# Optimization experiments

Measured on AMD Instinct MI355X. Metric: run time of the kernel, lower is better.

Reference implementation:

```python
import math
import jax
import jax.numpy as jnp
from jax import lax
import numpy as np

D_MODEL = 2048
BATCH = 4
SEQ = 2048
DEPTH = 2

CTX_LEN = 256
GRID_W = 64
EPS = 1e-6
N_BRANCH = 3

POOL_WINDOWS = (2, 4, 8, 16)
POOL_WIDTH = D_MODEL // 2
POOL_GROUP = POOL_WIDTH // len(POOL_WINDOWS)

DIFF_HEADS = 8
DIFF_HEAD_DIM = 64
DIFF_VDIM = 2 * DIFF_HEAD_DIM
DIFF_WIDTH = DIFF_HEADS * DIFF_VDIM
ROPE_THETA = 10000.0
Q_BLOCK = 128

GLA_HEADS = 4
GLA_DV = D_MODEL // 2 // GLA_HEADS
GLA_DK = GLA_DV // 2
GLA_KW = GLA_HEADS * GLA_DK
GLA_VW = GLA_HEADS * GLA_DV
GLA_RANK = 16
GLA_NORMALIZER = 16.0
GLA_CHUNK = 64

IN_SIZES = (POOL_WIDTH, POOL_WIDTH,
            DIFF_WIDTH, DIFF_WIDTH, DIFF_WIDTH, DIFF_WIDTH,
            GLA_KW, GLA_KW, GLA_VW, GLA_VW,
            GLA_RANK, GLA_RANK,
            N_BRANCH * D_MODEL)
D_IN = sum(IN_SIZES)


def split_in(z):
    idx = np.cumsum(IN_SIZES)[:-1].tolist()
    return jnp.split(z, idx, axis=-1)


def rms_norm(x, gain):
    xf = x.astype(jnp.float32)
    y = xf * lax.rsqrt(jnp.mean(xf * xf, axis=-1, keepdims=True) + EPS)
    return (y * gain.astype(jnp.float32)).astype(x.dtype)


def axial_rope(rows, cols):
    n_freq = DIFF_HEAD_DIM // 4
    inv = ROPE_THETA ** (-jnp.arange(n_freq, dtype=jnp.float32) / n_freq)
    ang = jnp.concatenate([rows.astype(jnp.float32)[:, None] * inv,
                           cols.astype(jnp.float32)[:, None] * inv], axis=-1)
    return jnp.cos(ang), jnp.sin(ang)


def apply_rope(t, cos, sin):
    half = DIFF_HEAD_DIM // 2
    tf = t.astype(jnp.float32)
    t1, t2 = tf[..., :half], tf[..., half:]
    cs = cos[None, :, None, None, :]
    sn = sin[None, :, None, None, :]
    return jnp.concatenate([t1 * cs - t2 * sn, t2 * cs + t1 * sn], axis=-1).astype(t.dtype)


def pool_mix(u, w_grp, scale):
    B, L, _ = u.shape
    uf = u.astype(jnp.float32)
    cs = jnp.concatenate([jnp.zeros_like(uf[:, :1]), jnp.cumsum(uf, axis=1)], axis=1)
    t = jnp.arange(L)
    groups = []
    for gi, w in enumerate(POOL_WINDOWS):
        sl = slice(gi * POOL_GROUP, (gi + 1) * POOL_GROUP)
        hi = jnp.clip(t + w // 2, 0, L)
        lo = jnp.clip(t - w // 2, 0, L)
        cnt = (hi - lo).astype(jnp.float32)[None, :, None]
        mean = (cs[:, hi, sl] - cs[:, lo, sl]) / cnt
        groups.append(mean - uf[:, :, sl])
    d = jnp.stack(groups, axis=2)
    y = jnp.einsum('blgc,gcd->blgd', d, w_grp.astype(jnp.float32)).reshape(B, L, POOL_WIDTH)
    return (y * scale.astype(jnp.float32)).astype(u.dtype)


def diff_attend(q, k, v, lam):
    s = jnp.einsum('bqhjd,bkhjd->bhjqk', q, k).astype(jnp.float32) * DIFF_HEAD_DIM ** -0.5
    p = jax.nn.softmax(s, axis=-1)
    a = p[:, :, 0] - lam * p[:, :, 1]
    return jnp.einsum('bhqk,bkhe->bqhe', a.astype(v.dtype), v)


def diff_post(o, subln, lambda_init):
    B, L = o.shape[:2]
    return (rms_norm(o, subln) * (1.0 - lambda_init)).reshape(B, L, DIFF_WIDTH)


def gla_log_decay(lr, w2, b):
    return jax.nn.log_sigmoid((lr @ w2 + b).astype(jnp.float32)) / GLA_NORMALIZER


def gla_chunk_scan(q, k, v, g, s0):
    B, L, H, _ = q.shape
    n = L // GLA_CHUNK
    C = GLA_CHUNK

    def chunks(t):
        return jnp.moveaxis(t.reshape(B, n, C, H, t.shape[-1]), 1, 0)

    lower = jnp.tril(jnp.ones((C, C), dtype=bool))[None, :, :, None, None]

    def step(s, inp):
        qc, kc, vc, gc = inp
        b = jnp.cumsum(gc, axis=1)
        o = jnp.einsum('bthk,bhkv->bthv', qc * jnp.exp(b), s)
        rel = jnp.exp(jnp.where(lower, b[:, :, None] - b[:, None], -jnp.inf))
        att = jnp.einsum('bthk,btshk,bshk->bhts', qc, rel, kc)
        o = o + jnp.einsum('bhts,bshv->bthv', att, vc)
        b_last = b[:, -1]
        s = s * jnp.exp(b_last)[..., None] + jnp.einsum(
            'bshk,bshv->bhkv', kc * jnp.exp(b_last[:, None] - b), vc)
        return s, o

    s, o = lax.scan(step, s0, (chunks(q), chunks(k), chunks(v), chunks(g)))
    return jnp.moveaxis(o, 0, 1).reshape(B, L, H, v.shape[-1]), s


def gla_final_state(k, v, g):
    b = jnp.cumsum(g, axis=1)
    return jnp.einsum('blhk,blhv->bhkv', k * jnp.exp(b[:, -1:] - b), v)


def gla_post(o, gain, gate):
    B, L = o.shape[:2]
    return rms_norm(o, gain).reshape(B, L, GLA_VW).astype(gate.dtype) * jax.nn.silu(gate)


def flip(t):
    return jnp.flip(t, axis=1)


def merge_branches(pool_o, diff_o, gla_o, mg, wbp, wbd, wbg, w_out):
    gp, gd, gg = jnp.split(jax.nn.sigmoid(mg), N_BRANCH, axis=-1)
    y = gp * (pool_o @ wbp) + gd * (diff_o @ wbd) + gg * (gla_o @ wbg)
    return y @ w_out


def hybrid_layer(x, ctx, c, c_ctx, cos, sin, norm_g, w_ada, b_ada, w_in, pool_w, pool_scale,
                 q_norm, k_norm, lam_q1, lam_k1, lam_q2, lam_k2, subln,
                 wgf, bgf, wgb, bgb, gla_norm, wbp, wbd, wbg, w_out,
                 lambda_init, need_ctx_out):
    B, L, _ = x.shape
    Lc = ctx.shape[1]
    shift, scale, gate = jnp.split(jax.nn.silu(c) @ w_ada + b_ada, 3, axis=-1)
    shift_c, scale_c, gate_c = jnp.split(jax.nn.silu(c_ctx) @ w_ada + b_ada, 3, axis=-1)
    h = rms_norm(x, norm_g) * (1.0 + scale[:, None]) + shift[:, None]
    hc = rms_norm(ctx, norm_g) * (1.0 + scale_c) + shift_c
    (pu, pg, dq, dk, dv, dg, gq, gk, gv, gg, glf, glb, mg) = split_in(h @ w_in)
    (pu_c, pg_c, dq_c, dk_c, dv_c, dg_c, gq_c, gk_c, gv_c, gg_c, glf_c, glb_c, mg_c) = split_in(hc @ w_in)

    pool_l = pool_mix(pu, pool_w, pool_scale) * jax.nn.silu(pg)

    def qk_heads(t, gain):
        return rms_norm(t.reshape(t.shape[0], t.shape[1], DIFF_HEADS, 2, DIFF_HEAD_DIM), gain)

    lam = (jnp.exp(jnp.sum(lam_q1.astype(jnp.float32) * lam_k1.astype(jnp.float32)))
           - jnp.exp(jnp.sum(lam_q2.astype(jnp.float32) * lam_k2.astype(jnp.float32)))
           + lambda_init)
    q_l = apply_rope(qk_heads(dq, q_norm), cos, sin)
    k_l = apply_rope(qk_heads(dk, k_norm), cos, sin)
    v_l = dv.reshape(B, L, DIFF_HEADS, DIFF_VDIM)
    k_c = qk_heads(dk_c, k_norm)
    v_c = dv_c.reshape(B, Lc, DIFF_HEADS, DIFF_VDIM)
    k_all = jnp.concatenate([k_c, k_l], axis=1)
    v_all = jnp.concatenate([v_c, v_l], axis=1)
    nb = L // Q_BLOCK
    qb = jnp.swapaxes(q_l.reshape(B, nb, Q_BLOCK, DIFF_HEADS, 2, DIFF_HEAD_DIM), 0, 1)
    o_l = lax.map(lambda qq: diff_attend(qq, k_all, v_all, lam), qb)
    o_l = jnp.swapaxes(o_l, 0, 1).reshape(B, L, DIFF_HEADS, DIFF_VDIM)
    diff_l = diff_post(o_l, subln, lambda_init) * jax.nn.silu(dg)

    def gla_inputs(tq, tk, tv, tlf, tlb):
        n = tq.shape[1]
        q_ = (tq.astype(jnp.float32) * GLA_DK ** -0.5).reshape(B, n, GLA_HEADS, GLA_DK)
        k_ = tk.astype(jnp.float32).reshape(B, n, GLA_HEADS, GLA_DK)
        v_ = tv.astype(jnp.float32).reshape(B, n, GLA_HEADS, GLA_DV)
        gf_ = gla_log_decay(tlf, wgf, bgf).reshape(B, n, GLA_HEADS, GLA_DK)
        gb_ = gla_log_decay(tlb, wgb, bgb).reshape(B, n, GLA_HEADS, GLA_DK)
        return q_, k_, v_, gf_, gb_

    ql, kl, vl, gfl, gbl = gla_inputs(gq, gk, gv, glf, glb)
    qc, kc, vc, gfc, gbc = gla_inputs(gq_c, gk_c, gv_c, glf_c, glb_c)
    s0 = jnp.zeros((B, GLA_HEADS, GLA_DK, GLA_DV), jnp.float32)
    if need_ctx_out:
        oc_f, s_f = gla_chunk_scan(qc, kc, vc, gfc, s0)
        oc_b, s_b = gla_chunk_scan(flip(qc), flip(kc), flip(vc), flip(gbc), s0)
        gla_c = gla_post(oc_f + flip(oc_b), gla_norm, gg_c)
    else:
        s_f = gla_final_state(kc, vc, gfc)
        s_b = gla_final_state(flip(kc), flip(vc), flip(gbc))
    ol_f, _ = gla_chunk_scan(ql, kl, vl, gfl, s_f)
    ol_b, _ = gla_chunk_scan(flip(ql), flip(kl), flip(vl), flip(gbl), s_b)
    gla_l = gla_post(ol_f + flip(ol_b), gla_norm, gg)

    x_new = x + gate[:, None] * merge_branches(pool_l, diff_l, gla_l, mg, wbp, wbd, wbg, w_out)
    if need_ctx_out:
        pool_c = pool_mix(pu_c, pool_w, pool_scale) * jax.nn.silu(pg_c)
        q_c = qk_heads(dq_c, q_norm)
        o_c = diff_attend(q_c, k_c, v_c, lam)
        diff_c = diff_post(o_c, subln, lambda_init) * jax.nn.silu(dg_c)
        ctx_new = ctx + gate_c * merge_branches(pool_c, diff_c, gla_c, mg_c, wbp, wbd, wbg, w_out)
    else:
        ctx_new = ctx
    return x_new, ctx_new


def setup_inputs(seed: int = 0) -> dict:
    key = jax.random.key(seed)
    ks = jax.random.split(key, 32)
    D = D_MODEL
    NL = DEPTH

    def nrm(k, shape, s):
        return jax.random.normal(k, shape, jnp.float32) * s

    return {
        "x": nrm(ks[0], (BATCH, SEQ, D), 1.0),
        "c": nrm(ks[1], (BATCH, D), 1.0),
        "ctx": nrm(ks[2], (BATCH, CTX_LEN, D), 1.0),
        "c_ctx": nrm(ks[3], (D,), 1.0),
        "norm_g": 1.0 + nrm(ks[4], (NL, D), 0.02),
        "w_ada": nrm(ks[5], (NL, D, 3 * D), 0.5 * D ** -0.5),
        "b_ada": nrm(ks[6], (NL, 3 * D), 0.01),
        "w_in": nrm(ks[7], (NL, D, D_IN), D ** -0.5),
        "pool_w": nrm(ks[8], (NL, len(POOL_WINDOWS), POOL_GROUP, POOL_GROUP), POOL_GROUP ** -0.5),
        "pool_scale": 1.0 + nrm(ks[9], (NL, POOL_WIDTH), 0.02),
        "diff_q_norm": 1.0 + nrm(ks[10], (NL, DIFF_HEAD_DIM), 0.02),
        "diff_k_norm": 1.0 + nrm(ks[11], (NL, DIFF_HEAD_DIM), 0.02),
        "diff_lam_q1": nrm(ks[12], (NL, DIFF_HEAD_DIM), 0.1),
        "diff_lam_k1": nrm(ks[13], (NL, DIFF_HEAD_DIM), 0.1),
        "diff_lam_q2": nrm(ks[14], (NL, DIFF_HEAD_DIM), 0.1),
        "diff_lam_k2": nrm(ks[15], (NL, DIFF_HEAD_DIM), 0.1),
        "diff_subln": 1.0 + nrm(ks[16], (NL, DIFF_VDIM), 0.02),
        "gla_w_gate_f": nrm(ks[17], (NL, GLA_RANK, GLA_KW), GLA_RANK ** -0.5),
        "gla_b_gate_f": nrm(ks[18], (NL, GLA_KW), 0.01),
        "gla_w_gate_b": nrm(ks[19], (NL, GLA_RANK, GLA_KW), GLA_RANK ** -0.5),
        "gla_b_gate_b": nrm(ks[20], (NL, GLA_KW), 0.01),
        "gla_norm": 1.0 + nrm(ks[21], (NL, GLA_DV), 0.02),
        "w_branch_pool": nrm(ks[22], (NL, POOL_WIDTH, D), POOL_WIDTH ** -0.5),
        "w_branch_diff": nrm(ks[23], (NL, DIFF_WIDTH, D), DIFF_WIDTH ** -0.5),
        "w_branch_gla": nrm(ks[24], (NL, GLA_VW, D), GLA_VW ** -0.5),
        "w_out": nrm(ks[25], (NL, D, D), D ** -0.5),
    }


def reference(x, c, ctx, c_ctx, norm_g, w_ada, b_ada, w_in, pool_w, pool_scale,
              diff_q_norm, diff_k_norm, diff_lam_q1, diff_lam_k1, diff_lam_q2, diff_lam_k2,
              diff_subln, gla_w_gate_f, gla_b_gate_f, gla_w_gate_b, gla_b_gate_b, gla_norm,
              w_branch_pool, w_branch_diff, w_branch_gla, w_out):
    L = x.shape[1]
# ... rest of the reference not shown
```

## Files before the change

### kernel.hip

```cpp
#include <hip/hip_runtime.h>
#include <hip/hip_cooperative_groups.h>
#include <cstdio>
#include <cstdint>
namespace cg = cooperative_groups;

#ifndef MK_N_LAUNCHES
#define MK_N_LAUNCHES 1
#endif

#define LAS __attribute__((address_space(3)))
typedef unsigned short bf16_t;
typedef short bf16x8 __attribute__((ext_vector_type(8)));
typedef float f32x4 __attribute__((ext_vector_type(4)));
typedef float f32x16 __attribute__((ext_vector_type(16)));
typedef unsigned u32x4 __attribute__((ext_vector_type(4)));
typedef unsigned u32x2 __attribute__((ext_vector_type(2)));

constexpr int DM = 2048, NB = 4, SEQ = 2048, LC = 256, ML = NB * SEQ, MC = NB * LC, MT = ML + MC;
constexpr int DIN = 15392, NZ = 15616;
constexpr int ZC_PU = 0, ZC_PG = 1024, ZC_DQ = 2048, ZC_DK = 3072, ZC_DV = 4096, ZC_DG = 5120, ZC_GQ = 6144, ZC_GK = 6656, ZC_GV = 7168, ZC_GG = 8192, ZC_LR = 9216, ZC_MG = 9472;
constexpr int LK = LC + SEQ;
constexpr float EPS = 1e-6f, LOG2E = 1.4426950408889634f;
constexpr int NPH = 15;

// ... 636 lines not shown
#pragma unroll
                    for (int e = 0; e < 16; ++e) y[e] *= 0.125f * LOG2E;
                    dst = isctx ? qnc + (((size_t)(b * 8 + h) * 2 + j) * LC + t) * 64 + 16 * m : qn + (((size_t)(b * 8 + h) * 2 + j) * SEQ + t) * 64 + 16 * m;
                } else dst = kn + (((size_t)(b * 8 + h) * 2 + j) * LK + (isctx ? t : LC + t)) * 64 + 16 * m;
                u32x4 w0, w1;
                w0.x = cvt_pk_bf16(y[0], y[1]); w0.y = cvt_pk_bf16(y[2], y[3]); w0.z = cvt_pk_bf16(y[4], y[5]); w0.w = cvt_pk_bf16(y[6], y[7]);
                w1.x = cvt_pk_bf16(y[8], y[9]); w1.y = cvt_pk_bf16(y[10], y[11]); w1.z = cvt_pk_bf16(y[12], y[13]); w1.w = cvt_pk_bf16(y[14], y[15]);
                *(u32x4*)dst = w0; *(u32x4*)(dst + 8) = w1;
            }
        }
    }
}

constexpr int GL_Q = 0, GL_K = 17408, GL_KH = 34816, GL_VT = 53248, GL_ATT = 57856, GL_ST = 67072;
__device__ __forceinline__ void gla_unit(const Args& a, int l, LAS unsigned char* lds, int item) {
    const int tid = opaque_tid(), lane = tid & 63, w = __builtin_amdgcn_readfirstlane(tid >> 6);
    const int vs = item & 7, dir = (item >> 3) & 1, h = (item >> 4) & 3, b = item >> 6;
    const bool need_ctx = (l == 0);
    unsigned char* ws = opaque_ptr(a.ws);
    const bf16_t* z = (const bf16_t*)(ws + OFF_Z);
    const bf16_t* gq = (const bf16_t*)(ws + OFF_GQ + dir * SZ_G) + h * 128;
    const bf16_t* gk = (const bf16_t*)(ws + OFF_GK + dir * SZ_G) + h * 128;
    const bf16_t* gh = (const bf16_t*)(ws + OFF_GH + dir * SZ_G) + (size_t)h * 128 * 64;
    const float* dec = (const float*)(ws + OFF_DEC) + (size_t)dir * 144 * 512 + h * 128;
    bf16_t* od = (bf16_t*)(ws + OFF_OF + (size_t)dir * MT * 1024 * 2) + h * 256 + vs * 32;
    const bf16_t* gvt = (const bf16_t*)(ws + OFF_GVT) + (size_t)(h * 256 + vs * 32) * 64;
    const int fr = lane & 15, fq = lane >> 4;
    f32x4 sacc[2] = {(f32x4){0.f, 0.f, 0.f, 0.f}, (f32x4){0.f, 0.f, 0.f, 0.f}};
    for (int i = tid; i < 32 * 136 / 2; i += 512) ((LAS unsigned*)(lds + GL_ST))[i] = 0u;
    u32x4 rqA[2], rkA[2], rhA[2], rvA, rqB[2], rkB[2], rhB[2], rvB; float rdecA, rdecB;
    auto rowbase = [&](int s) -> int { if (s < 4) { const int ci = dir == 0 ? s : 3 - s; return ML + b * LC + 64 * ci; } const int ci = dir == 0 ? s - 4 : 35 - s; return b * SEQ + 64 * ci; };
#define GLA_LOADA(s) do { const int _rb = rowbase(s); _Pragma("unroll") for (int _i = 0; _i < 2; ++_i) { const int _idx = tid + 512 * _i, _r = _idx >> 4, _c = (_idx & 15) * 8; const size_t _o = (size_t)(_rb + _r) * 512 + _c; \
        rqA[_i] = *(const u32x4*)(gq + _o); rkA[_i] = *(const u32x4*)(gk + _o); rhA[_i] = *(const u32x4*)(gh + ((size_t)(_rb >> 6) * 512 + (_idx >> 3)) * 64 + (_idx & 7) * 8); } \
        if (tid < 256) rvA = *(const u32x4*)(gvt + ((size_t)(_rb >> 6) * 1024 + (tid >> 3)) * 64 + (tid & 7) * 8); \
        rdecA = dec[(size_t)(_rb >> 6) * 512 + 16 * w + fr]; } while (0)
#define GLA_LOADB(s) do { const int _rb = rowbase(s); _Pragma("unroll") for (int _i = 0; _i < 2; ++_i) { const int _idx = tid + 512 * _i, _r = _idx >> 4, _c = (_idx & 15) * 8; const size_t _o = (size_t)(_rb + _r) * 512 + _c; \
        rqB[_i] = *(const u32x4*)(gq + _o); rkB[_i] = *(const u32x4*)(gk + _o); rhB[_i] = *(const u32x4*)(gh + ((size_t)(_rb >> 6) * 512 + (_idx >> 3)) * 64 + (_idx & 7) * 8); } \
        if (tid < 256) rvB = *(const u32x4*)(gvt + ((size_t)(_rb >> 6) * 1024 + (tid >> 3)) * 64 + (tid & 7) * 8); \
        rdecB = dec[(size_t)(_rb >> 6) * 512 + 16 * w + fr]; } while (0)
    GLA_LOADA(0); GLA_LOADB(1);
    for (int s0_ = 0; s0_ < 36; s0_ += 2) {
      { const int s = s0_;
        const int rb = rowbase(s);
        const float dk = rdecA;
#pragma unroll
        for (int i = 0; i < 2; ++i) { const int idx = tid + 512 * i, r = idx >> 4, c = (idx & 15) * 8;
            *(LAS u32x4*)(lds + GL_Q + r * 272 + c * 2) = rqA[i]; *(LAS u32x4*)(lds + GL_K + r * 272 + c * 2) = rkA[i];
            const int s0 = (idx & 7) * 8, p1 = (s0 & 32) + 8 * ((s0 & 15) >> 2) + 4 * ((s0 >> 4) & 1);
            *(LAS u32x2*)(lds + GL_KH + (idx >> 3) * 144 + p1 * 2) = (u32x2){rhA[i].x, rhA[i].y}; *(LAS u32x2*)(lds + GL_KH + (idx >> 3) * 144 + (p1 + 8) * 2) = (u32x2){rhA[i].z, rhA[i].w}; }
        if (tid < 256) { const int s0 = (tid & 7) * 8, p1 = (s0 & 32) + 8 * ((s0 & 15) >> 2) + 4 * ((s0 >> 4) & 1);
            *(LAS u32x2*)(lds + GL_VT + (tid >> 3) * 144 + p1 * 2) = (u32x2){rvA.x, rvA.y}; *(LAS u32x2*)(lds + GL_VT + (tid >> 3) * 144 + (p1 + 8) * 2) = (u32x2){rvA.z, rvA.w}; }
        __syncthreads();
        if (s + 2 < 36) GLA_LOADA(s + 2);
        const int tt = w >> 1, vt = w & 1;
        bf16x8 pb[2];
        {
            f32x4 at[4];
#pragma unroll
            for (int st = 0; st < 4; ++st) { f32x4 acc = (f32x4){0.f, 0.f, 0.f, 0.f};
#pragma unroll
                for (int kk = 0; kk < 4; ++kk) { const bf16x8 af = *(const LAS bf16x8*)(lds + GL_K + (16 * st + fr) * 272 + (32 * kk + 8 * fq) * 2);
                    const bf16x8 bfr = *(const LAS bf16x8*)(lds + GL_Q + (16 * tt + fr) * 272 + (32 * kk + 8 * fq) * 2);
                    acc = __builtin_amdgcn_mfma_f32_16x16x32_bf16(af, bfr, acc, 0, 0, 0); }
#pragma unroll
                for (int j = 0; j < 4; ++j) { const int sc = 16 * st + 4 * fq + j, t = 16 * tt + fr; const bool keep = dir == 0 ? (sc <= t) : (sc >= t); acc[j] = keep ? acc[j] : 0.f; }
                at[st] = acc; }
#pragma unroll
            for (int p = 0; p < 2; ++p) { u32x4 pw; pw.x = cvt_pk_bf16(at[2 * p][0], at[2 * p][1]); pw.y = cvt_pk_bf16(at[2 * p][2], at[2 * p][3]);
                pw.z = cvt_pk_bf16(at[2 * p + 1][0], at[2 * p + 1][1]); pw.w = cvt_pk_bf16(at[2 * p + 1][2], at[2 * p + 1][3]); pb[p] = __builtin_bit_cast(bf16x8, pw); }
        }
        {
            f32x4 acc = (f32x4){0.f, 0.f, 0.f, 0.f};
#pragma unroll
            for (int kk = 0; kk < 4; ++kk) { const bf16x8 af = *(const LAS bf16x8*)(lds + GL_ST + (16 * vt + fr) * 272 + (32 * kk + 8 * fq) * 2);
                const bf16x8 bfr = *(const LAS bf16x8*)(lds + GL_Q + (16 * tt + fr) * 272 + (32 * kk + 8 * fq) * 2);
                acc = __builtin_amdgcn_mfma_f32_16x16x32_bf16(af, bfr, acc, 0, 0, 0); }
#pragma unroll
            for (int p = 0; p < 2; ++p) { const bf16x8 af = *(const LAS bf16x8*)(lds + GL_VT + (16 * vt + fr) * 144 + (32 * p + 8 * fq) * 2);
                acc = __builtin_amdgcn_mfma_f32_16x16x32_bf16(af, pb[p], acc, 0, 0, 0); }
            if (s >= 4 || need_ctx) { u32x2 wv; wv.x = cvt_pk_bf16(acc[0], acc[1]); wv.y = cvt_pk_bf16(acc[2], acc[3]);
                *(u32x2*)(od + (size_t)(rb + 16 * tt + fr) * 1024 + 16 * vt + 4 * fq) = wv; }
        }
#pragma unroll
        for (int vt2 = 0; vt2 < 2; ++vt2) { f32x4 acc = sacc[vt2] * dk;
#pragma unroll
            for (int kk = 0; kk < 2; ++kk) { const bf16x8 af = *(const LAS bf16x8*)(lds + GL_VT + (16 * vt2 + fr) * 144 + (32 * kk + 8 * fq) * 2);
                const bf16x8 bfr = *(const LAS bf16x8*)(lds + GL_KH + (16 * w + fr) * 144 + (32 * kk + 8 * fq) * 2);
                acc = __builtin_amdgcn_mfma_f32_16x16x32_bf16(af, bfr, acc, 0, 0, 0); }
            sacc[vt2] = acc; }
        __syncthreads();
#pragma unroll
        for (int vt = 0; vt < 2; ++vt)
#pragma unroll
            for (int j = 0; j < 4; ++j) *(LAS bf16_t*)(lds + GL_ST + (16 * vt + 4 * fq + j) * 272 + (16 * w + fr) * 2) = f2bf(sacc[vt][j]);
      }
      { const int s = s0_ + 1;
        const int rb = rowbase(s);
        const float dk = rdecB;
#pragma unroll
        for (int i = 0; i < 2; ++i) { const int idx = tid + 512 * i, r = idx >> 4, c = (idx & 15) * 8;
            *(LAS u32x4*)(lds + GL_Q + r * 272 + c * 2) = rqB[i]; *(LAS u32x4*)(lds + GL_K + r * 272 + c * 2) = rkB[i];
            const int s0 = (idx & 7) * 8, p1 = (s0 & 32) + 8 * ((s0 & 15) >> 2) + 4 * ((s0 >> 4) & 1);
            *(LAS u32x2*)(lds + GL_KH + (idx >> 3) * 144 + p1 * 2) = (u32x2){rhB[i].x, rhB[i].y}; *(LAS u32x2*)(lds + GL_KH + (idx >> 3) * 144 + (p1 + 8) * 2) = (u32x2){rhB[i].z, rhB[i].w}; }
        if (tid < 256) { const int s0 = (tid & 7) * 8, p1 = (s0 & 32) + 8 * ((s0 & 15) >> 2) + 4 * ((s0 >> 4) & 1);
            *(LAS u32x2*)(lds + GL_VT + (tid >> 3) * 144 + p1 * 2) = (u32x2){rvB.x, rvB.y}; *(LAS u32x2*)(lds + GL_VT + (tid >> 3) * 144 + (p1 + 8) * 2) = (u32x2){rvB.z, rvB.w}; }
        __syncthreads();
        if (s + 2 < 36) GLA_LOADB(s + 2);
        const int tt = w >> 1, vt = w & 1;
        bf16x8 pb[2];
        {
            f32x4 at[4];
#pragma unroll
            for (int st = 0; st < 4; ++st) { f32x4 acc = (f32x4){0.f, 0.f, 0.f, 0.f};
#pragma unroll
                for (int kk = 0; kk < 4; ++kk) { const bf16x8 af = *(const LAS bf16x8*)(lds + GL_K + (16 * st + fr) * 272 + (32 * kk + 8 * fq) * 2);
                    const bf16x8 bfr = *(const LAS bf16x8*)(lds + GL_Q + (16 * tt + fr) * 272 + (32 * kk + 8 * fq) * 2);
                    acc = __builtin_amdgcn_mfma_f32_16x16x32_bf16(af, bfr, acc, 0, 0, 0); }
#pragma unroll
                for (int j = 0; j < 4; ++j) { const int sc = 16 * st + 4 * fq + j, t = 16 * tt + fr; const bool keep = dir == 0 ? (sc <= t) : (sc >= t); acc[j] = keep ? acc[j] : 0.f; }
                at[st] = acc; }
#pragma unroll
            for (int p = 0; p < 2; ++p) { u32x4 pw; pw.x = cvt_pk_bf16(at[2 * p][0], at[2 * p][1]); pw.y = cvt_pk_bf16(at[2 * p][2], at[2 * p][3]);
                pw.z = cvt_pk_bf16(at[2 * p + 1][0], at[2 * p + 1][1]); pw.w = cvt_pk_bf16(at[2 * p + 1][2], at[2 * p + 1][3]); pb[p] = __builtin_bit_cast(bf16x8, pw); }
        }
        {
            f32x4 acc = (f32x4){0.f, 0.f, 0.f, 0.f};
#pragma unroll
            for (int kk = 0; kk < 4; ++kk) { const bf16x8 af = *(const LAS bf16x8*)(lds + GL_ST + (16 * vt + fr) * 272 + (32 * kk + 8 * fq) * 2);
                const bf16x8 bfr = *(const LAS bf16x8*)(lds + GL_Q + (16 * tt + fr) * 272 + (32 * kk + 8 * fq) * 2);
                acc = __builtin_amdgcn_mfma_f32_16x16x32_bf16(af, bfr, acc, 0, 0, 0); }
#pragma unroll
            for (int p = 0; p < 2; ++p) { const bf16x8 af = *(const LAS bf16x8*)(lds + GL_VT + (16 * vt + fr) * 144 + (32 * p + 8 * fq) * 2);
                acc = __builtin_amdgcn_mfma_f32_16x16x32_bf16(af, pb[p], acc, 0, 0, 0); }
            if (s >= 4 || need_ctx) { u32x2 wv; wv.x = cvt_pk_bf16(acc[0], acc[1]); wv.y = cvt_pk_bf16(acc[2], acc[3]);
                *(u32x2*)(od + (size_t)(rb + 16 * tt + fr) * 1024 + 16 * vt + 4 * fq) = wv; }
        }
#pragma unroll
        for (int vt2 = 0; vt2 < 2; ++vt2) { f32x4 acc = sacc[vt2] * dk;
#pragma unroll
            for (int kk = 0; kk < 2; ++kk) { const bf16x8 af = *(const LAS bf16x8*)(lds + GL_VT + (16 * vt2 + fr) * 144 + (32 * kk + 8 * fq) * 2);
                const bf16x8 bfr = *(const LAS bf16x8*)(lds + GL_KH + (16 * w + fr) * 144 + (32 * kk + 8 * fq) * 2);
                acc = __builtin_amdgcn_mfma_f32_16x16x32_bf16(af, bfr, acc, 0, 0, 0); }
            sacc[vt2] = acc; }
        __syncthreads();
#pragma unroll
        for (int vt = 0; vt < 2; ++vt)
#pragma unroll
            for (int j = 0; j < 4; ++j) *(LAS bf16_t*)(lds + GL_ST + (16 * vt + 4 * fq + j) * 272 + (16 * w + fr) * 2) = f2bf(sacc[vt][j]);
      }
    }
    __syncthreads();
#undef GLA_LOADA
#undef GLA_LOADB
}

constexpr int AT_BUF = 36864, AT_K = 0, AT_V = 18432;
template <bool SHIFT>
__device__ __forceinline__ void attn_unit(LAS unsigned char* lds, const bf16_t* qbase, int Lq, int q0, const bf16_t* kbase, const bf16_t* vtbase, int nkeys,
                                          float c2, float lam, float post_scale, const float* subln, const bf16_t* dg, bf16_t* outp, int row0) {
    const int tid = opaque_tid(), lane = tid & 63, w = __builtin_amdgcn_readfirstlane(tid >> 6), q32 = lane & 31, hi = lane >> 5;
    const int j = w >> 2, qg = w & 3;
    bf16x8 qf[4];
#pragma unroll
    for (int kk = 0; kk < 4; ++kk) qf[kk] = *(const bf16x8*)(qbase + ((size_t)j * Lq + q0 + 32 * qg + q32) * 64 + 16 * kk + 8 * hi);
    f32x16 o[4];
#pragma unroll
    for (int vt = 0; vt < 4; ++vt)
#pragma unroll
        for (int r = 0; r < 16; ++r) o[vt][r] = 0.f;
    float lsum = 0.f;
    const int nt = nkeys >> 6;
    u32x4 skA[2], svA[2];
#define AT_LOAD(sk, sv, i) do { _Pragma("unroll") for (int _c = 0; _c < 2; ++_c) { const int _idx = tid + 512 * _c; \
        sk[_c] = *(const u32x4*)(kbase + ((size_t)(_idx >> 9) * LK + 64 * (i) + ((_idx & 511) >> 3)) * 64 + (_idx & 7) * 8); \
        sv[_c] = *(const u32x4*)(vtbase + (size_t)(_idx >> 3) * LK + 64 * (i) + (_idx & 7) * 8); } } while (0)
#define AT_STORE(sk, sv, p) do { _Pragma("unroll") for (int _c = 0; _c < 2; ++_c) { const int _idx = tid + 512 * _c; \
        *(LAS u32x4*)(lds + (p) * AT_BUF + AT_K + ((_idx >> 9) * 64 + ((_idx & 511) >> 3)) * 144 + (_idx & 7) * 16) = sk[_c]; \
        *(LAS u32x4*)(lds + (p) * AT_BUF + AT_V + (_idx >> 3) * 144 + (_idx & 7) * 16) = sv[_c]; } } while (0)
#define AT_KF(kb, kk) (*(const LAS bf16x8*)(Kb + (32 * (kb) + q32) * 144 + (16 * (kk) + 8 * hi) * 2))
#define AT_VF(ks, vt) (*(const LAS bf16x8*)(Vb + (32 * (vt) + q32) * 144 + (16 * (ks) + 8 * hi) * 2))
#define AT_TILE(p) do { \
        LAS unsigned char* Kb = lds + (p) * AT_BUF + AT_K + j * (64 * 144); LAS unsigned char* Vb = lds + (p) * AT_BUF + AT_V; \
        bf16x8 kf[4], vf[4], vg[4]; \
        _Pragma("unroll") for (int kk = 0; kk < 4; ++kk) kf[kk] = AT_KF(0, kk); \
        _Pragma("unroll") for (int kb = 0; kb < 2; ++kb) { \
            _Pragma("unroll") for (int vt = 0; vt < 4; ++vt) vf[vt] = AT_VF(2 * kb, vt); \
            __builtin_amdgcn_sched_barrier(0); \
            f32x16 s; \
            _Pragma("unroll") for (int r = 0; r < 16; ++r) s[r] = 0.f; \
            _Pragma("unroll") for (int kk = 0; kk < 4; ++kk) s = __builtin_amdgcn_mfma_f32_32x32x16_bf16(kf[kk], qf[kk], s, 0, 0, 0); \
            __builtin_amdgcn_sched_barrier(0); \
            _Pragma("unroll") for (int vt = 0; vt < 4; ++vt) vg[vt] = AT_VF(2 * kb + 1, vt); \
            if (kb == 0) { _Pragma("unroll") for (int kk = 0; kk < 4; ++kk) kf[kk] = AT_KF(1, kk); } \
            __builtin_amdgcn_sched_barrier(0); \
            _Pragma("unroll") for (int r = 0; r < 16; ++r) { s[r] = __builtin_amdgcn_exp2f(SHIFT ? s[r] - c2 : s[r]); lsum += s[r]; } \
            u32x4 pw0, pw1; \
            pw0.x = cvt_pk_bf16(s[0], s[1]); pw0.y = cvt_pk_bf16(s[2], s[3]); pw0.z = cvt_pk_bf16(s[4], s[5]); pw0.w = cvt_pk_bf16(s[6], s[7]); \
            pw1.x = cvt_pk_bf16(s[8], s[9]); pw1.y = cvt_pk_bf16(s[10], s[11]); pw1.z = cvt_pk_bf16(s[12], s[13]); pw1.w = cvt_pk_bf16(s[14], s[15]); \
            const bf16x8 pb0 = __builtin_bit_cast(bf16x8, pw0), pb1 = __builtin_bit_cast(bf16x8, pw1); \
            _Pragma("unroll") for (int vt = 0; vt < 4; ++vt) o[vt] = __builtin_amdgcn_mfma_f32_32x32x16_bf16(vf[vt], pb0, o[vt], 0, 0, 0); \
            _Pragma("unroll") for (int vt = 0; vt < 4; ++vt) o[vt] = __builtin_amdgcn_mfma_f32_32x32x16_bf16(vg[vt], pb1, o[vt], 0, 0, 0); \
            __builtin_amdgcn_sched_barrier(0); \
        } } while (0)
    AT_LOAD(skA, svA, 0); AT_STORE(skA, svA, 0);
    __syncthreads();
    for (int i = 0; i < nt; i += 2) {
        AT_LOAD(skA, svA, i + 1);
        AT_TILE(0);
        AT_STORE(skA, svA, 1);
        __syncthreads();
        if (i + 2 < nt) AT_LOAD(skA, svA, i + 2);
        AT_TILE(1);
        if (i + 2 < nt) AT_STORE(skA, svA, 0);
        __syncthreads();
    }
#undef AT_TILE
#undef AT_KF
#undef AT_VF
#undef AT_LOAD
#undef AT_STORE
    lsum += __shfl_xor(lsum, 32);
    LAS float* xch = (LAS float*)lds + (size_t)qg * 4096 + lane;
    if (j == 1) {
        const float sc = lam / lsum;
#pragma unroll
        for (int vt = 0; vt < 4; ++vt)
#pragma unroll
            for (int r = 0; r < 16; ++r) xch[(vt * 16 + r) * 64] = o[vt][r] * sc;
    }
    __syncthreads();
    if (j == 0) {
        const float i0 = 1.f / lsum;
        float ss = 0.f;
#pragma unroll
        for (int vt = 0; vt < 4; ++vt)
#pragma unroll
            for (int r = 0; r < 16; ++r) { const float v = o[vt][r] * i0 - xch[(vt * 16 + r) * 64]; o[vt][r] = v; ss += v * v; }
        ss += __shfl_xor(ss, 32);
        const float rstd = rsqrtf(ss * (1.f / 128.f) + EPS) * post_scale;
        const size_t row = (size_t)row0 + 32 * qg + q32;
#pragma unroll
        for (int vt = 0; vt < 4; ++vt)
#pragma unroll
            for (int g4 = 0; g4 < 4; ++g4) {
                const int v0 = 32 * vt + 8 * g4 + 4 * hi;
                const u32x2 gz = *(const u32x2*)(dg + row * NZ + v0);
                const f32x4 sl = *(const f32x4*)(subln + v0);
                const float r0 = o[vt][4 * g4 + 0] * rstd * sl[0] * silu_f(bflo(gz.x)), r1 = o[vt][4 * g4 + 1] * rstd * sl[1] * silu_f(bfhi(gz.x));
                const float r2 = o[vt][4 * g4 + 2] * rstd * sl[2] * silu_f(bflo(gz.y)), r3 = o[vt][4 * g4 + 3] * rstd * sl[3] * silu_f(bfhi(gz.y));
                u32x2 wv; wv.x = cvt_pk_bf16(r0, r1); wv.y = cvt_pk_bf16(r2, r3);
                *(u32x2*)(outp + row * 1024 + v0) = wv;
            }
    }
    __syncthreads();
}

__device__ __forceinline__ void phase_mix(const Args& a, int l, LAS unsigned char* lds) {
    const int G = opaque_s(gridDim.x);
    unsigned char* ws = opaque_ptr(a.ws);
    const bool need_ctx = (l == 0);
#ifndef NO_GLA
    for (int it = BID; it < 256; it += G) gla_unit(a, l, lds, ((it & 7) * 4 + (it >> 6)) * 8 + ((it >> 3) & 7));
#if defined(REPEAT_SUB) && REPEAT_SUB == 1
    for (int it = BID; it < 256; it += G) gla_unit(a, l, lds, it);
#endif
#endif
#ifndef NO_ATT
    {
        const float* scal = (const float*)(ws + OFF_SCAL) + l * 4;
        const float lam = scal[0], c2 = scal[1], post = 1.f - scal[2];
        const bf16_t* z = (const bf16_t*)(ws + OFF_Z);
        const int nun = 512 + (need_ctx ? 64 : 0);
        const bool big = c2 > 48.f;
#define ATTN_UNIT(...) do { if (big) attn_unit<true>(__VA_ARGS__); else attn_unit<false>(__VA_ARGS__); } while (0)
#if defined(REPEAT_SUB) && REPEAT_SUB == 2
        for (int rep = 0; rep < 2; ++rep)
#endif
        for (int u = BID; u < nun; u += G) {
            if (u < 512) { const int vc = (u & 7) * 64 + (u >> 3), bh = vc >> 4, qb = vc & 15, b = bh >> 3, h = bh & 7;
                ATTN_UNIT(lds, (const bf16_t*)(ws + OFF_QN) + (size_t)bh * 2 * SEQ * 64, SEQ, 128 * qb, (const bf16_t*)(ws + OFF_KN) + (size_t)bh * 2 * LK * 64,
                          (const bf16_t*)(ws + OFF_VT) + (size_t)bh * 128 * LK, LK, c2, lam, post, inp(I_SUBLN) + l * 128, z + ZC_DG + h * 128, (bf16_t*)(ws + OFF_DIFFO) + h * 128, b * SEQ + 128 * qb);
            } else { const int uu = u - 512, bh = uu >> 1, qb = uu & 1, b = bh >> 3, h = bh & 7;
                ATTN_UNIT(lds, (const bf16_t*)(ws + OFF_QNC) + (size_t)bh * 2 * LC * 64, LC, 128 * qb, (const bf16_t*)(ws + OFF_KN) + (size_t)bh * 2 * LK * 64,
                          (const bf16_t*)(ws + OFF_VT) + (size_t)bh * 128 * LK, LC, c2, lam, post, inp(I_SUBLN) + l * 128, z + ZC_DG + h * 128, (bf16_t*)(ws + OFF_DIFFO) + h * 128, ML + b * LC + 128 * qb);
            }
        }
    }
#endif
#ifndef NO_POOL
    {
        const int Mrows = need_ctx ? MT : ML;
        pg8::Gemm g{(const bf16_t*)(ws + OFF_DPOOL), (const bf16_t*)(ws + OFF_POOLT + (size_t)l * SZ_POOLT), Mrows, 1024, 256, 1024, 256, 256};
        pg8::StaticOrder S; S.init(Mrows, 1024, G, BID);
        pg8::EpiPool E{(bf16_t*)(ws + OFF_POOLO), (const bf16_t*)(ws + OFF_PGATE)};
        pg8::gemm_phase<pg8::EpiPool, pg8::StaticOrder, true, true>(lds, g, S, E);
    }
#endif
}

__device__ __forceinline__ void phase_post(const Args& a, int l) {
    const int tid = opaque_tid(), lane = tid & 63, wave = tid >> 6, G = opaque_s(gridDim.x);
    const int gw = BID * 8 + wave, NGW = G * 8;
    unsigned char* ws = opaque_ptr(a.ws);
    const bf16_t* z = (const bf16_t*)(ws + OFF_Z);
    const bf16_t* of = (const bf16_t*)(ws + OFF_OF); const bf16_t* ob = of + (size_t)MT * 1024;
    bf16_t* go = (bf16_t*)(ws + OFF_GLAO);
    const int Mrows = (l == 0) ? MT : ML;
    const float* gn = inp(I_GLAN) + l * 256 + ((16 * lane) & 255);
    for (int row = gw; row < Mrows; row += NGW) {
        float x[16], y[16], gz[16];
        const size_t o = (size_t)row * 1024 + 16 * lane;
        unpack8(*(const u32x4*)(of + o), x); unpack8(*(const u32x4*)(of + o + 8), x + 8);
        unpack8(*(const u32x4*)(ob + o), y); unpack8(*(const u32x4*)(ob + o + 8), y + 8);
        unpack8(*(const u32x4*)(z + (size_t)row * NZ + ZC_GG + 16 * lane), gz); unpack8(*(const u32x4*)(z + (size_t)row * NZ + ZC_GG + 16 * lane + 8), gz + 8);
        float ss = 0.f;
#pragma unroll
        for (int e = 0; e < 16; ++e) { x[e] += y[e]; ss += x[e] * x[e]; }
        ss += __shfl_xor(ss, 1); ss += __shfl_xor(ss, 2); ss += __shfl_xor(ss, 4); ss += __shfl_xor(ss, 8);
        const float rstd = rsqrtf(ss * (1.f / 256.f) + EPS);
        float r[16];
#pragma unroll
        for (int e = 0; e < 16; ++e) r[e] = x[e] * rstd * gn[e] * silu_f(gz[e]);
        u32x4 w0, w1;
        w0.x = cvt_pk_bf16(r[0], r[1]); w0.y = cvt_pk_bf16(r[2], r[3]); w0.z = cvt_pk_bf16(r[4], r[5]); w0.w = cvt_pk_bf16(r[6], r[7]);
        w1.x = cvt_pk_bf16(r[8], r[9]); w1.y = cvt_pk_bf16(r[10], r[11]); w1.z = cvt_pk_bf16(r[12], r[13]); w1.w = cvt_pk_bf16(r[14], r[15]);
        *(u32x4*)(go + o) = w0; *(u32x4*)(go + o + 8) = w1;
    }
}

#define XB_TMO      128
#define XB_XCNT(j)  (256  + 64 * (j))
#define XB_XSUB(j)  (1280 + 64 * (j))
#define XB_XGEN(j)  (2304 + 64 * (j))
#define XB_TOP      3328
#define XB_TOPGEN   3392
#define XCD_BAR_WORDS 3456
#define XB_SPIN_CAP (1u << 18)

__device__ __forceinline__ unsigned xb_ld(unsigned* p)              { return __hip_atomic_load(p, __ATOMIC_RELAXED, __HIP_MEMORY_SCOPE_AGENT); }
__device__ __forceinline__ unsigned xb_add(unsigned* p, unsigned v) { return __hip_atomic_fetch_add(p, v, __ATOMIC_RELAXED, __HIP_MEMORY_SCOPE_AGENT); }
__device__ __forceinline__ unsigned xb_xcc_id() { return (unsigned)__builtin_amdgcn_s_getreg((3 << 11) | 20) & 0xFu; }
#define XB_SPIN(cond, bar) do { unsigned _sp = 0; while (cond) { __builtin_amdgcn_s_sleep(1); \
    if ((++_sp & 255u) == 0u) { if (xb_ld(&(bar)[XB_TMO])) break; if (_sp > XB_SPIN_CAP) { atomicAdd(&(bar)[XB_TMO], 1u); break; } } } } while (0)

struct XcdBarrier {
    unsigned* bar; unsigned x;
    volatile LAS unsigned* st;
};

__device__ __forceinline__ XcdBarrier xcd_barrier_post(unsigned* bar, volatile LAS unsigned* st) {
    XcdBarrier b; b.bar = bar; b.x = xb_xcc_id(); b.st = st;
    if (threadIdx.x == 0) (void)xb_add(&bar[XB_XCNT(b.x)], 1u);
    return b;
}
__device__ __forceinline__ void xcd_barrier_complete(unsigned* bar, unsigned x, unsigned& nloc, unsigned& nx) {
    const unsigned G = gridDim.x * gridDim.y * gridDim.z;
    unsigned sum, cnt, mine, sp = 0u;
    for (;;) {
        sum = 0u; cnt = 0u; mine = 0u;
#pragma unroll
        for (unsigned j = 0; j < 16; ++j) { const unsigned c = xb_ld(&bar[XB_XCNT(j)]); sum += c; cnt += (c > 0u) ? 1u : 0u; mine = (j == x) ? c : mine; }
        if (sum == G) break;
        __builtin_amdgcn_s_sleep(1);
        if ((++sp & 255u) == 0u) { if (xb_ld(&bar[XB_TMO])) break; if (sp > XB_SPIN_CAP) { atomicAdd(&bar[XB_TMO], 1u); break; } }
    }
    nloc = mine > 0u ? mine : 1u; nx = cnt > 0u ? cnt : 1u;
}

__device__ __forceinline__ void xcd_barrier(const XcdBarrier& b) {
    asm volatile("s_waitcnt vmcnt(0)" ::: "memory");
    __syncthreads();
    if (threadIdx.x == 0) {
        unsigned* bar = b.bar;
        __builtin_amdgcn_s_waitcnt(0);
        unsigned nloc = b.st[0], nx = b.st[1];
        if (nloc == 0u) { xcd_barrier_complete(bar, b.x, nloc, nx); b.st[0] = nloc; b.st[1] = nx; }
        const unsigned old = xb_add(&bar[XB_XSUB(b.x)], 1u);
        const unsigned gen = old / nloc;
        if (old + 1u == (gen + 1u) * nloc) {
            __builtin_amdgcn_fence(__ATOMIC_RELEASE, "agent");
            asm volatile("s_waitcnt vmcnt(0)" ::: "memory");
            const unsigned og = xb_add(&bar[XB_TOP], 1u);
            const unsigned tg = og / nx;
            if (og + 1u == (tg + 1u) * nx) xb_add(&bar[XB_TOPGEN], 1u);
            else XB_SPIN(xb_ld(&bar[XB_TOPGEN]) == tg, bar);
            __builtin_amdgcn_fence(__ATOMIC_ACQUIRE, "agent");
            xb_add(&bar[XB_XGEN(b.x)], 1u);
            asm volatile("s_waitcnt vmcnt(0)" ::: "memory");
        } else {
            XB_SPIN(xb_ld(&bar[XB_XGEN(b.x)]) == gen, bar);
            __builtin_amdgcn_fence(__ATOMIC_ACQUIRE, "agent");
            asm volatile("s_waitcnt vmcnt(0)" ::: "memory");
        }
    }
    __syncthreads();
}

#ifndef REPEAT_K
#define REPEAT_K -1
#endif
#define SEAM() do { XcdBarrier xb; xb.bar = (unsigned*)(opaque_ptr(a.ws) + OFF_BAR); xb.x = xb_xcc_id(); xb.st = (volatile LAS unsigned*)(lds + 131072 + 512); xcd_barrier(xb); } while (0)
#define REP(k) for (int rep_ = 0; rep_ < (REPEAT_K == (k) ? 2 : 1); ++rep_)
template <int l> __device__ __forceinline__ void run_layer(const Args& a, LAS unsigned char* lds) {
    constexpr int Mout = (l == 0) ? MT : ML;
    REP(0) phase_norm(a, l);
    SEAM();
    REP(1) {
        unsigned char* ws = opaque_ptr(a.ws); const int G = opaque_s(gridDim.x);
        pg8::Gemm g{(const bf16_t*)(ws + OFF_H), (const bf16_t*)(ws + OFF_WIN + (size_t)l * SZ_WIN), MT, NZ, DM, DM, DM, 0};
        pg8::EpiBf16 E{(bf16_t*)(ws + OFF_Z), NZ};
        if (l == 0) { pg8::StaticOrder S; S.init(MT, NZ, G, BID); pg8::gemm_phase<pg8::EpiBf16, pg8::StaticOrder, true, true>(lds, g, S, E);
 }
        else { pg8::CtxSkipOrder S; S.init(G, BID); pg8::gemm_phase<pg8::EpiBf16, pg8::CtxSkipOrder, true, true>(lds, g, S, E); }
    }
    SEAM();
    REP(2) phase_prep(a, l, lds);
    SEAM();
    REP(3) phase_mix(a, l, lds);
    SEAM();
    REP(4) phase_post(a, l);
    SEAM();
    REP(5) {
        unsigned char* ws = opaque_ptr(a.ws); const int G = opaque_s(gridDim.x);
        pg8::SegOrder3 S; S.base.init(Mout, DM, G, BID);
        const bf16_t* wb = (const bf16_t*)(ws + OFF_WB + (size_t)l * SZ_WB);
        pg8::Gemm g{(const bf16_t*)(ws + OFF_POOLO), wb, Mout, DM, 1024, 1024, 1024, 0,
                    (const bf16_t*)(ws + OFF_DIFFO), (const bf16_t*)(ws + OFF_GLAO), wb + (size_t)DM * 1024, wb + (size_t)2 * DM * 1024};
        pg8::EpiMerge3 E{(bf16_t*)(ws + OFF_H), (const bf16_t*)(ws + OFF_Z) + ZC_MG};
        pg8::gemm_phase<pg8::EpiMerge3, pg8::SegOrder3, true, true, 3>(lds, g, S, E);
        if (l == 0 && rep_ == 0) {
            const int rem = ((Mout / 256) * (DM / 256)) % G, bid = BID;
            if (rem == 0) { ada_items(a, lds, 1, bid, G); convert_layer_weights(a, lds, 1, bid * 8 + (int)(threadIdx.x >> 6), G * 8); }
            else if (bid >= rem) { ada_items(a, lds, 1, G - 1 - bid, G - rem); convert_layer_weights(a, lds, 1, (bid - rem) * 8 + (int)(threadIdx.x >> 6), (G - rem) * 8); }
        }
    }
    SEAM();
    REP(6) {
        unsigned char* ws = opaque_ptr(a.ws); const int G = opaque_s(gridDim.x);
        pg8::Gemm g{(const bf16_t*)(ws + OFF_H), (const bf16_t*)(ws + OFF_WOUT + (size_t)l * SZ_WOUT), Mout, DM, DM, DM, DM, 0};
        pg8::StaticOrder S; S.init(Mout, DM, G, BID);
        pg8::EpiOut E{l == 0 ? inp(I_X) : (const float*)(ws + OFF_X1), l == 0 ? inp(I_CTX) : (const float*)(ws + OFF_X1) + (size_t)ML * DM,
// ... 41 lines not shown
```

Baseline: 2.326 ms.

## Rebalance GLA and attention work per block with a wider GLA unit

Adds gla_unit2, which processes 64 value columns per item with register double-buffered prefetch of the next chunk, halving the GLA item count to 128. When the grid has 256 blocks, the mix phase statically assigns each of the first 128 blocks one GLA item plus one attention unit (and a context unit at layer 0), and gives each of the other 128 blocks three attention units. The goal is to even out per-block load and cut tail imbalance in the mix phase. The old dynamic loop remains as a fallback for other grid sizes, and the new path depends on the relative costs of GLA and attention units being close to the ones assumed here.

Measured after the change: 2.225 ms. 4.4% less time.

```diff
diff --git a/kernel.hip b/kernel.hip
--- a/kernel.hip
+++ b/kernel.hip
@@ -812,6 +812,81 @@
     __syncthreads();
 #undef GLA_LOADA
 #undef GLA_LOADB
+}
+
+
+constexpr int G2_Q = 0, G2_K = 17408, G2_KH = 34816, G2_VT = 53248, G2_ST = 62464;
+__device__ __forceinline__ void gla_unit2(const Args& a, int l, LAS unsigned char* lds, int item) {
+    const int tid = opaque_tid(), lane = tid & 63, w = __builtin_amdgcn_readfirstlane(tid >> 6);
+    const int vs2 = item & 3, dir = (item >> 2) & 1, h = (item >> 3) & 3, b = item >> 5;
+    const bool need_ctx = (l == 0);
+    unsigned char* ws = opaque_ptr(a.ws);
+    const bf16_t* gq = (const bf16_t*)(ws + OFF_GQ + dir * SZ_G) + h * 128;
+    const bf16_t* gk = (const bf16_t*)(ws + OFF_GK + dir * SZ_G) + h * 128;
+    const bf16_t* gh = (const bf16_t*)(ws + OFF_GH + dir * SZ_G) + (size_t)h * 128 * 64;
+    const float* dec = (const float*)(ws + OFF_DEC) + (size_t)dir * 144 * 512 + h * 128;
+    bf16_t* od = (bf16_t*)(ws + OFF_OF + (size_t)dir * MT * 1024 * 2) + h * 256 + vs2 * 64;
+    const bf16_t* gvt = (const bf16_t*)(ws + OFF_GVT) + (size_t)(h * 256 + vs2 * 64) * 64;
+    const int fr = lane & 15, fq = lane >> 4;
+    f32x4 sacc[4];
+#pragma unroll
+    for (int i = 0; i < 4; ++i) sacc[i] = (f32x4){0.f, 0.f, 0.f, 0.f};
+    for (int i = tid; i < 64 * 136 / 2; i += 512) ((LAS unsigned*)(lds + G2_ST))[i] = 0u;
+    u32x4 rqA[2], rkA[2], rhA[2], rvA, rqB[2], rkB[2], rhB[2], rvB; float rdecA, rdecB;
+    auto rowbase = [&](int s) -> int { if (s < 4) { const int ci = dir == 0 ? s : 3 - s; return ML + b * LC + 64 * ci; } const int ci = dir == 0 ? s - 4 : 35 - s; return b * SEQ + 64 * ci; };
+#define G2_LOAD(X, s) do { const int _rb = rowbase(s); _Pragma("unroll") for (int _i = 0; _i < 2; ++_i) { const int _idx = tid + 512 * _i, _r = _idx >> 4, _c = (_idx & 15) * 8; const size_t _o = (size_t)(_rb + _r) * 512 + _c; \
+        rq##X[_i] = *(const u32x4*)(gq + _o); rk##X[_i] = *(const u32x4*)(gk + _o); rh##X[_i] = *(const u32x4*)(gh + ((size_t)(_rb >> 6) * 512 + (_idx >> 3)) * 64 + (_idx & 7) * 8); } \
+        rv##X = *(const u32x4*)(gvt + ((size_t)(_rb >> 6) * 1024 + (tid >> 3)) * 64 + (tid & 7) * 8); \
+        rdec##X = dec[(size_t)(_rb >> 6) * 512 + 16 * w + fr]; } while (0)
+#define G2_STEP(X, s) do { \
+        const int rb = rowbase(s); const float dk = rdec##X; \
+        _Pragma("unroll") for (int i = 0; i < 2; ++i) { const int idx = tid + 512 * i, r = idx >> 4, c = (idx & 15) * 8; \
+            *(LAS u32x4*)(lds + G2_Q + r * 272 + c * 2) = rq##X[i]; *(LAS u32x4*)(lds + G2_K + r * 272 + c * 2) = rk##X[i]; \
+            const int s0 = (idx & 7) * 8, p1 = (s0 & 32) + 8 * ((s0 & 15) >> 2) + 4 * ((s0 >> 4) & 1); \
+            *(LAS u32x2*)(lds + G2_KH + (idx >> 3) * 144 + p1 * 2) = (u32x2){rh##X[i].x, rh##X[i].y}; *(LAS u32x2*)(lds + G2_KH + (idx >> 3) * 144 + (p1 + 8) * 2) = (u32x2){rh##X[i].z, rh##X[i].w}; } \
+        { const int s0 = (tid & 7) * 8, p1 = (s0 & 32) + 8 * ((s0 & 15) >> 2) + 4 * ((s0 >> 4) & 1); \
+            *(LAS u32x2*)(lds + G2_VT + (tid >> 3) * 144 + p1 * 2) = (u32x2){rv##X.x, rv##X.y}; *(LAS u32x2*)(lds + G2_VT + (tid >> 3) * 144 + (p1 + 8) * 2) = (u32x2){rv##X.z, rv##X.w}; } \
+        __syncthreads(); \
+        if ((s) + 2 < 36) G2_LOAD(X, (s) + 2); \
+        const int tt = w >> 1, vp = w & 1; \
+        { \
+            bf16x8 qf[4], kf[4][4]; \
+            _Pragma("unroll") for (int kk = 0; kk < 4; ++kk) qf[kk] = *(const LAS bf16x8*)(lds + G2_Q + (16 * tt + fr) * 272 + (32 * kk + 8 * fq) * 2); \
+            _Pragma("unroll") for (int st = 0; st < 4; ++st) _Pragma("unroll") for (int kk = 0; kk < 4; ++kk) kf[st][kk] = *(const LAS bf16x8*)(lds + G2_K + (16 * st + fr) * 272 + (32 * kk + 8 * fq) * 2); \
+            __builtin_amdgcn_sched_barrier(0); \
+            f32x4 at[4]; \
+            _Pragma("unroll") for (int st = 0; st < 4; ++st) at[st] = (f32x4){0.f, 0.f, 0.f, 0.f}; \
+            _Pragma("unroll") for (int kk = 0; kk < 4; ++kk) _Pragma("unroll") for (int st = 0; st < 4; ++st) at[st] = __builtin_amdgcn_mfma_f32_16x16x32_bf16(kf[st][kk], qf[kk], at[st], 0, 0, 0); \
+            __builtin_amdgcn_sched_barrier(0); \
+            bf16x8 sf[2][4], vfr[4][2], khf[2], vfo[2][2]; \
+            _Pragma("unroll") for (int i = 0; i < 2; ++i) _Pragma("unroll") for (int kk = 0; kk < 4; ++kk) sf[i][kk] = *(const LAS bf16x8*)(lds + G2_ST + (16 * (2 * vp + i) + fr) * 272 + (32 * kk + 8 * fq) * 2); \
+            _Pragma("unroll") for (int v2 = 0; v2 < 4; ++v2) _Pragma("unroll") for (int kk = 0; kk < 2; ++kk) vfr[v2][kk] = *(const LAS bf16x8*)(lds + G2_VT + (16 * v2 + fr) * 144 + (32 * kk + 8 * fq) * 2); \
+            _Pragma("unroll") for (int kk = 0; kk < 2; ++kk) khf[kk] = *(const LAS bf16x8*)(lds + G2_KH + (16 * w + fr) * 144 + (32 * kk + 8 * fq) * 2); \
+            _Pragma("unroll") for (int i = 0; i < 2; ++i) _Pragma("unroll") for (int p = 0; p < 2; ++p) vfo[i][p] = *(const LAS bf16x8*)(lds + G2_VT + (16 * (2 * vp + i) + fr) * 144 + (32 * p + 8 * fq) * 2); \
+            __builtin_amdgcn_sched_barrier(0); \
+            _Pragma("unroll") for (int v2 = 0; v2 < 4; ++v2) { f32x4 acc = sacc[v2] * dk; \
+                _Pragma("unroll") for (int kk = 0; kk < 2; ++kk) acc = __builtin_amdgcn_mfma_f32_16x16x32_bf16(vfr[v2][kk], khf[kk], acc, 0, 0, 0); \
+                sacc[v2] = acc; } \
+            f32x4 oacc[2]; \
+            _Pragma("unroll") for (int i = 0; i < 2; ++i) { oacc[i] = (f32x4){0.f, 0.f, 0.f, 0.f}; \
+                _Pragma("unroll") for (int kk = 0; kk < 4; ++kk) oacc[i] = __builtin_amdgcn_mfma_f32_16x16x32_bf16(sf[i][kk], qf[kk], oacc[i], 0, 0, 0); } \
+            bf16x8 pb[2]; \
+            _Pragma("unroll") for (int st = 0; st < 4; ++st) _Pragma("unroll") for (int j = 0; j < 4; ++j) { const int sc = 16 * st + 4 * fq + j, t = 16 * tt + fr; const bool keep = dir == 0 ? (sc <= t) : (sc >= t); at[st][j] = keep ? at[st][j] : 0.f; } \
+            _Pragma("unroll") for (int p = 0; p < 2; ++p) { u32x4 pw; pw.x = cvt_pk_bf16(at[2 * p][0], at[2 * p][1]); pw.y = cvt_pk_bf16(at[2 * p][2], at[2 * p][3]); \
+                pw.z = cvt_pk_bf16(at[2 * p + 1][0], at[2 * p + 1][1]); pw.w = cvt_pk_bf16(at[2 * p + 1][2], at[2 * p + 1][3]); pb[p] = __builtin_bit_cast(bf16x8, pw); } \
+            _Pragma("unroll") for (int i = 0; i < 2; ++i) { \
+                _Pragma("unroll") for (int p = 0; p < 2; ++p) oacc[i] = __builtin_amdgcn_mfma_f32_16x16x32_bf16(vfo[i][p], pb[p], oacc[i], 0, 0, 0); \
+                if ((s) >= 4 || need_ctx) { u32x2 wv; wv.x = cvt_pk_bf16(oacc[i][0], oacc[i][1]); wv.y = cvt_pk_bf16(oacc[i][2], oacc[i][3]); \
+                    *(u32x2*)(od + (size_t)(rb + 16 * tt + fr) * 1024 + 16 * (2 * vp + i) + 4 * fq) = wv; } } \
+        } \
+        __syncthreads(); \
+        _Pragma("unroll") for (int v2 = 0; v2 < 4; ++v2) _Pragma("unroll") for (int j = 0; j < 4; ++j) *(LAS bf16_t*)(lds + G2_ST + (16 * v2 + 4 * fq + j) * 272 + (16 * w + fr) * 2) = f2bf(sacc[v2][j]); \
+    } while (0)
+    G2_LOAD(A, 0); G2_LOAD(B, 1);
+    for (int s0_ = 0; s0_ < 36; s0_ += 2) { G2_STEP(A, s0_); G2_STEP(B, s0_ + 1); }
+    __syncthreads();
+#undef G2_LOAD
+#undef G2_STEP
 }
 
 constexpr int AT_BUF = 36864, AT_K = 0, AT_V = 18432;
@@ -919,34 +994,31 @@
     const int G = opaque_s(gridDim.x);
     unsigned char* ws = opaque_ptr(a.ws);
     const bool need_ctx = (l == 0);
-#ifndef NO_GLA
-    for (int it = BID; it < 256; it += G) gla_unit(a, l, lds, ((it & 7) * 4 + (it >> 6)) * 8 + ((it >> 3) & 7));
-#if defined(REPEAT_SUB) && REPEAT_SUB == 1
-    for (int it = BID; it < 256; it += G) gla_unit(a, l, lds, it);
-#endif
-#endif
-#ifndef NO_ATT
-    {
-        const float* scal = (const float*)(ws + OFF_SCAL) + l * 4;
-        const float lam = scal[0], c2 = scal[1], post = 1.f - scal[2];
-        const bf16_t* z = (const bf16_t*)(ws + OFF_Z);
+    const float* scal = (const float*)(ws + OFF_SCAL) + l * 4;
+    const float lam = scal[0], c2 = scal[1], post = 1.f - scal[2];
+    const bf16_t* z = (const bf16_t*)(ws + OFF_Z);
+    const bool big = c2 > 48.f;
+#define ATTN_UNIT(...) do { if (big) attn_unit<true>(__VA_ARGS__); else attn_unit<false>(__VA_ARGS__); } while (0)
+#define ATTN_LATENT(vc_) do { const int vc = (vc_), bh = vc >> 4, qb = vc & 15, b = bh >> 3, h = bh & 7; \
+        ATTN_UNIT(lds, (const bf16_t*)(ws + OFF_QN) + (size_t)bh * 2 * SEQ * 64, SEQ, 128 * qb, (const bf16_t*)(ws + OFF_KN) + (size_t)bh * 2 * LK * 64, \
+                  (const bf16_t*)(ws + OFF_VT) + (size_t)bh * 128 * LK, LK, c2, lam, post, inp(I_SUBLN) + l * 128, z + ZC_DG + h * 128, (bf16_t*)(ws + OFF_DIFFO) + h * 128, b * SEQ + 128 * qb); } while (0)
+#define ATTN_CTX(uu_) do { const int uu = (uu_), bh = uu >> 1, qb = uu & 1, b = bh >> 3, h = bh & 7; \
+        ATTN_UNIT(lds, (const bf16_t*)(ws + OFF_QNC) + (size_t)bh * 2 * LC * 64, LC, 128 * qb, (const bf16_t*)(ws + OFF_KN) + (size_t)bh * 2 * LK * 64, \
+                  (const bf16_t*)(ws + OFF_VT) + (size_t)bh * 128 * LK, LC, c2, lam, post, inp(I_SUBLN) + l * 128, z + ZC_DG + h * 128, (bf16_t*)(ws + OFF_DIFFO) + h * 128, ML + b * LC + 128 * qb); } while (0)
+    if (G == 256) {
+        const int B_ = BID;
+        if (B_ < 128) {
+            gla_unit2(a, l, lds, ((B_ & 7) * 4 + (B_ >> 5)) * 4 + ((B_ >> 3) & 3));
+            { const int u = 384 + B_; ATTN_LATENT((u & 7) * 64 + (u >> 3)); }
+            if (need_ctx && B_ < 64) ATTN_CTX(B_);
+        } else {
+            for (int k = 0; k < 3; ++k) { const int u = (B_ - 128) + 128 * k; ATTN_LATENT((u & 7) * 64 + (u >> 3)); }
+        }
+    } else {
+        for (int it = BID; it < 256; it += G) gla_unit(a, l, lds, ((it & 7) * 4 + (it >> 6)) * 8 + ((it >> 3) & 7));
         const int nun = 512 + (need_ctx ? 64 : 0);
-        const bool big = c2 > 48.f;
-#define ATTN_UNIT(...) do { if (big) attn_unit<true>(__VA_ARGS__); else attn_unit<false>(__VA_ARGS__); } while (0)
-#if defined(REPEAT_SUB) && REPEAT_SUB == 2
-        for (int rep = 0; rep < 2; ++rep)
-#endif
-        for (int u = BID; u < nun; u += G) {
-            if (u < 512) { const int vc = (u & 7) * 64 + (u >> 3), bh = vc >> 4, qb = vc & 15, b = bh >> 3, h = bh & 7;
-                ATTN_UNIT(lds, (const bf16_t*)(ws + OFF_QN) + (size_t)bh * 2 * SEQ * 64, SEQ, 128 * qb, (const bf16_t*)(ws + OFF_KN) + (size_t)bh * 2 * LK * 64,
-                          (const bf16_t*)(ws + OFF_VT) + (size_t)bh * 128 * LK, LK, c2, lam, post, inp(I_SUBLN) + l * 128, z + ZC_DG + h * 128, (bf16_t*)(ws + OFF_DIFFO) + h * 128, b * SEQ + 128 * qb);
-            } else { const int uu = u - 512, bh = uu >> 1, qb = uu & 1, b = bh >> 3, h = bh & 7;
-                ATTN_UNIT(lds, (const bf16_t*)(ws + OFF_QNC) + (size_t)bh * 2 * LC * 64, LC, 128 * qb, (const bf16_t*)(ws + OFF_KN) + (size_t)bh * 2 * LK * 64,
-                          (const bf16_t*)(ws + OFF_VT) + (size_t)bh * 128 * LK, LC, c2, lam, post, inp(I_SUBLN) + l * 128, z + ZC_DG + h * 128, (bf16_t*)(ws + OFF_DIFFO) + h * 128, ML + b * LC + 128 * qb);
-            }
-        }
-    }
-#endif
+        for (int u = BID; u < nun; u += G) { if (u < 512) ATTN_LATENT((u & 7) * 64 + (u >> 3)); else ATTN_CTX(u - 512); }
+    }
 #ifndef NO_POOL
     {
         const int Mrows = need_ctx ? MT : ML;
```
